# Kernel tuning notes

Hardware: AMD Instinct MI355X
Metric: run time of the kernel (lower is better)

The kernel has to match this reference:

```python
"""Hybrid streaming-encoder trunk: 4 interleaved layers (multi-scale pooling mixer / HGRN2 recurrence),
each followed by an adaLN-modulated SwiGLU FFN, pre-RMSNorm, plain residuals, final RMSNorm.

Inputs:  x (BATCH, SEQ, D_MODEL) float32, c (BATCH, D_MODEL) float32 conditioning vector, plus parameters.
Output:  (BATCH, SEQ, D_MODEL).
"""
import jax, jax.numpy as jnp
from jax import lax

D_MODEL = 2048
BATCH = 2
SEQ = 8192
DEPTH = 4

CHUNK = 64
N_MIXERS = 2
POOL_WINDOWS = (2, 4, 8, 16)
N_POOL_GROUPS = len(POOL_WINDOWS)
POOL_GROUP_DIM = D_MODEL // N_POOL_GROUPS
HGRN_EXPAND = 128
HGRN_HEADS = D_MODEL // HGRN_EXPAND
HGRN_DK = HGRN_EXPAND
HGRN_DV = D_MODEL // HGRN_HEADS
D_FF = -(-8 * D_MODEL // (3 * 256)) * 256
N_MOD = 6
EPS = 1e-6


def rms_norm(x, gain):
    xf = x.astype(jnp.float32)
    y = xf * lax.rsqrt(jnp.mean(xf * xf, axis=-1, keepdims=True) + EPS)
    return (y * gain.astype(jnp.float32)).astype(x.dtype)


def pool_mixer(h, w_group, chan_scale):
    B, S, D = h.shape
    hg = h.astype(jnp.float32).reshape(B, S, N_POOL_GROUPS, POOL_GROUP_DIM)
    cs = jnp.cumsum(hg, axis=1)
    pos = jnp.arange(1, S + 1, dtype=jnp.float32)
    outs = []
    for g, w in enumerate(POOL_WINDOWS):
        csg = cs[:, :, g]
        lo = jnp.concatenate([jnp.zeros((B, w, POOL_GROUP_DIM), jnp.float32), csg[:, :S - w]], axis=1)
        mean = (csg - lo) / jnp.minimum(pos, float(w))[None, :, None]
        outs.append(mean - hg[:, :, g])
    d = jnp.stack(outs, axis=2).astype(h.dtype)
    y = jnp.einsum('bsgc,gcd->bsgd', d, w_group).reshape(B, S, D)
    return y * chan_scale


def hgrn_lower_bounds(lb_params):
    p = jax.nn.softmax(lb_params.astype(jnp.float32), axis=0)
    return jnp.cumsum(p, axis=0) - p[0]


def hgrn2_mixer(h, w_in, w_out, out_norm_gain, lower_bound):
    B, S, D = h.shape
    nc = S // CHUNK
    proj = h @ w_in
    q, f_pre, v, g_out = jnp.split(proj, 4, axis=-1)
    f = lower_bound + (1.0 - lower_bound) * jax.nn.sigmoid(f_pre.astype(jnp.float32))
    log_f = jnp.log(f)
    k = 1.0 - f

    def to_chunks(t, dh):
        return t.astype(jnp.float32).reshape(B, nc, CHUNK, HGRN_HEADS, dh).transpose(1, 0, 3, 2, 4)

    qc = to_chunks(q, HGRN_DK)
    kc = to_chunks(k, HGRN_DK)
    vc = to_chunks(v, HGRN_DV)
    bc = jnp.cumsum(to_chunks(log_f, HGRN_DK), axis=3)
    mask = jnp.tril(jnp.ones((CHUNK, CHUNK), dtype=bool))

    def step(state, xs):
        q_c, k_c, v_c, b_c = xs
        diff = b_c[:, :, :, None, :] - b_c[:, :, None, :, :]
        decay = jnp.exp(jnp.where(mask[:, :, None], diff, -jnp.inf))
        scores = jnp.einsum('bhtd,bhsd,bhtsd->bhts', q_c, k_c, decay)
        o = (jnp.einsum('bhts,bhsv->bhtv', scores, v_c)
             + jnp.einsum('bhtd,bhdv->bhtv', q_c * jnp.exp(b_c), state))
        b_end = b_c[:, :, -1, :]
        state = (state * jnp.exp(b_end)[..., None]
                 + jnp.einsum('bhsd,bhsv->bhdv', k_c * jnp.exp(b_end[:, :, None, :] - b_c), v_c))
        return state, o

    state0 = jnp.zeros((B, HGRN_HEADS, HGRN_DK, HGRN_DV), jnp.float32)
    _, o = lax.scan(step, state0, (qc, kc, vc, bc))
    o = o.transpose(1, 0, 3, 2, 4).reshape(B, S, HGRN_HEADS, HGRN_DV)
    o = o * lax.rsqrt(jnp.mean(o * o, axis=-1, keepdims=True) + EPS)
    o = o.reshape(B, S, D) * out_norm_gain.astype(jnp.float32) * jax.nn.silu(g_out.astype(jnp.float32))
    return o.astype(h.dtype) @ w_out


def swiglu(h, w_in, w_out):
    a, b = jnp.split(h @ w_in, 2, axis=-1)
    return (jax.nn.silu(a) * b) @ w_out


def setup_inputs(seed: int = 0) -> dict:
    key = jax.random.key(seed)
    ks = jax.random.split(key, 16)
    n_pool = (DEPTH + 1) // 2
    n_hgrn = DEPTH // 2
    D, G = D_MODEL, POOL_GROUP_DIM
    nrm = jax.random.normal
    f32 = jnp.float32
    return {
        'x': nrm(ks[0], (BATCH, SEQ, D), f32),
        'c': nrm(ks[1], (BATCH, D), f32),
        'norm_mix_gain': 1.0 + 0.02 * nrm(ks[2], (DEPTH, D), f32),
        'norm_ffn_gain': 1.0 + 0.02 * nrm(ks[3], (DEPTH, D), f32),
        'w_ada': 0.5 * D ** -0.5 * nrm(ks[4], (DEPTH, D, N_MOD * D), f32),
        'b_ada': 0.02 * nrm(ks[5], (DEPTH, N_MOD * D), f32),
        'pool_w': G ** -0.5 * nrm(ks[6], (n_pool, N_POOL_GROUPS, G, G), f32),
        'pool_scale': 1.0 + 0.02 * nrm(ks[7], (n_pool, D), f32),
        'hgrn_w_in': D ** -0.5 * nrm(ks[8], (n_hgrn, D, 4 * D), f32),
        'hgrn_w_out': D ** -0.5 * nrm(ks[9], (n_hgrn, D, D), f32),
        'hgrn_norm_gain': 1.0 + 0.02 * nrm(ks[10], (n_hgrn, D), f32),
        'hgrn_lb': 1.0 + 0.1 * nrm(ks[11], (DEPTH, D), f32),
        'w_ffn_in': D ** -0.5 * nrm(ks[12], (DEPTH, D, 2 * D_FF), f32),
        'w_ffn_out': D_FF ** -0.5 * nrm(ks[13], (DEPTH, D_FF, D), f32),
        'final_gain': 1.0 + 0.02 * nrm(ks[14], (D,), f32),
    }


def reference(x, c, norm_mix_gain, norm_ffn_gain, w_ada, b_ada, pool_w, pool_scale,
              hgrn_w_in, hgrn_w_out, hgrn_norm_gain, hgrn_lb, w_ffn_in, w_ffn_out, final_gain):
    lower_bounds = hgrn_lower_bounds(hgrn_lb)
    cond = jax.nn.silu(c)
    for layer in range(DEPTH):
        mod = cond @ w_ada[layer] + b_ada[layer]
        sh_m, sc_m, g_m, sh_f, sc_f, g_f = jnp.split(mod[:, None, :], N_MOD, axis=-1)
        h = rms_norm(x, norm_mix_gain[layer]) * (1.0 + sc_m) + sh_m
        j = layer // N_MIXERS
        if layer % N_MIXERS == 0:
            y = pool_mixer(h, pool_w[j], pool_scale[j])
        else:
            y = hgrn2_mixer(h, hgrn_w_in[j], hgrn_w_out[j], hgrn_norm_gain[j],
                            lower_bounds[layer].astype(jnp.float32))
        x = x + g_m * y
        h = rms_norm(x, norm_ffn_gain[layer]) * (1.0 + sc_f) + sh_f
        x = x + g_f * swiglu(h, w_ffn_in[layer], w_ffn_out[layer])
    return rms_norm(x, final_gain)
```

## Files before the change

### kernel.hip

```cpp
#include <hip/hip_runtime.h>
#include <cstdio>
#include <cstdint>
namespace pg8 {
#define PG8_LAS __attribute__((address_space(3)))
typedef unsigned short bf16_t;
typedef short bf16x8 __attribute__((ext_vector_type(8)));
typedef float f32x4 __attribute__((ext_vector_type(4)));
typedef unsigned u32x4 __attribute__((ext_vector_type(4)));
constexpr int BM = 256, BK = 64, HALF = 128, HTB = HALF * BK * 2  , STAGE_BYTES = 8 * HTB, NXCD = 8, WGM = 8;

__host__ __device__ __forceinline__ int lds_byte(int r, int c) { const int st = (r >> 4) * 2 + (c >> 5), rr = r & 15, cc = c & 31, ob = rr * 64 + cc * 2; return st * 1024 + (ob ^ (((ob >> 9) & 1) << 5)); }
__host__ __device__ __forceinline__ void stage_rc(int b, int& R, int& C) { const int st = b / 1024, sb = b % 1024, swz = sb ^ (((sb >> 9) & 1) << 5); R = (st >> 1) * 16 + swz / 64; C = (st & 1) * 32 + (swz % 64) / 2; }
__host__ __device__ __forceinline__ int perm32(int rho) { const int n = rho >> 4, i = rho & 15; return 8 * (i >> 2) + 4 * n + (i & 3); }

struct Unit { int pm, pn; };
struct Gemm { const bf16_t* A; const bf16_t* Bt; int lda, ldb, K, agrp_bytes; };

struct StaticOrder {
    int nM, nN, nwg, G, c;
    __host__ __device__ void init(int M, int N, int G_, int c_) { nM = M / BM; nN = N / BM; nwg = nM * nN; G = G_; c = c_; }
    __host__ __device__ bool next(int i, Unit& u) const {
        const long L = (long)i * G + c; if (L >= nwg) return false;
        int wgid = (int)L; { const int q = nwg / NXCD, r = nwg % NXCD, xcd = wgid % NXCD, off = wgid / NXCD; wgid = (xcd < r ? xcd * (q + 1) : r * (q + 1) + (xcd - r) * q) + off; }
        const int nig = WGM * nN, gid = wgid / nig, fm = gid * WGM, gsz = (nM - fm) < WGM ? (nM - fm) : WGM;
// ... 32 lines not shown
#define PG8_WAIT_V(n) do { if (!(XP & 16)) asm volatile("s_waitcnt vmcnt(" #n ")" ::: "memory"); } while (0)
#define PG8_WAIT_L(n) asm volatile("s_waitcnt lgkmcnt(" #n ")" ::: "memory")
#define PG8_BAR __builtin_amdgcn_s_barrier()
#define PG8_SCHED __builtin_amdgcn_sched_barrier(0)
    Unit cur, nxt; int ui = 0;
    if (!S.next(0, cur)) return;
    f32x4 acc[2][2][4][2];
#pragma unroll
    for (int a = 0; a < 2; ++a)
#pragma unroll
        for (int b = 0; b < 2; ++b)
#pragma unroll
            for (int m = 0; m < 4; ++m)
#pragma unroll
                for (int n = 0; n < 2; ++n) acc[a][b][m][n] = (f32x4){0.f, 0.f, 0.f, 0.f};
    bf16x8 At[4][2], B0[2][2], B1[2][2];
    if (XP & 2) { bf16x8 pat; _Pragma("unroll") for (int q = 0; q < 8; ++q) pat[q] = (short)(0x3c00 + ((tid * 37 + q * 11) & 0x3ff));
        _Pragma("unroll") for (int m = 0; m < 4; ++m) _Pragma("unroll") for (int k = 0; k < 2; ++k) At[m][k] = pat;
        _Pragma("unroll") for (int n = 0; n < 2; ++n) _Pragma("unroll") for (int k = 0; k < 2; ++k) { B0[n][k] = pat; B1[n][k] = pat; } }
    unsigned cA = (unsigned)cur.pm * tstepA + (unsigned)(cur.pn >> 1) * g.agrp_bytes, cB = (unsigned)cur.pn * tstepB;
    S.a_ready(cur);
    if constexpr (SP2) {
        PG8_STAGE_B(PG8_SB(0, 0), cB, voffB); PG8_STAGE_B(PG8_SB(0, 1), cB + hstepB, voffB); PG8_STAGE_A(PG8_SA(0, 0), cA, voffA); PG8_STAGE_A(PG8_SA(0, 1), cA + hstepA, voffA);
        if (wr == 1) PG8_BAR;
        PG8_WAIT_V(2); PG8_BAR;
        PG8_STAGE_B(PG8_SB(1, 0), cB + kstep, voffB); PG8_STAGE_A(PG8_SA(1, 0), cA + kstep, voffA); PG8_STAGE_B(PG8_SB(1, 1), cB + hstepB + kstep, voffB);
        PG8_WAIT_V(6); PG8_BAR;
    } else {
        PG8_STAGE_B(PG8_SB(0, 0), cB, voffB); PG8_STAGE_A(PG8_SA(0, 0), cA, voffA); PG8_STAGE_B(PG8_SB(0, 1), cB + hstepB, voffB); PG8_STAGE_A(PG8_SA(0, 1), cA + hstepA, voffA);
        if (wr == 1) PG8_BAR;
        PG8_WAIT_V(4); PG8_BAR;
        PG8_STAGE_B(PG8_SB(1, 0), cB + kstep, voffB); PG8_STAGE_A(PG8_SA(1, 0), cA + kstep, voffA); PG8_STAGE_B(PG8_SB(1, 1), cB + hstepB + kstep, voffB);
        PG8_WAIT_V(6); PG8_BAR;
    }
    for (;;) {
        const bool has_next = S.next(ui + 1, nxt);
        const unsigned nA = has_next ? (unsigned)nxt.pm * tstepA + (unsigned)(nxt.pn >> 1) * g.agrp_bytes : cA, nB = has_next ? (unsigned)nxt.pn * tstepB : cB;
        for (int t = 0; t < nt; t += 2) {
            const bool last = (t == nt - 2);
            const unsigned a1 = cA + (unsigned)(t + 1) * kstep;
            const unsigned a2 = last ? nA : cA + (unsigned)(t + 2) * kstep, b2 = last ? nB : cB + (unsigned)(t + 2) * kstep;
            const unsigned a3 = a2 + kstep, b3 = b2 + kstep;
            if (last && has_next) S.a_ready(nxt);
            if constexpr (SP2) {
            PG8_LDB(B0, 0, 0); PG8_LDB(B1, 0, 1); PG8_SCHED; PG8_LDA(At, 0, 0); PG8_STAGE_A(PG8_SA(1, 1), a1 + hstepA, voffA);
            PG8_WAIT_V(8); PG8_WAIT_L(0); PG8_BAR; PG8_MMA(0, 0, At, B0); PG8_MMA(0, 1, At, B1); PG8_BAR; PG8_SCHED;
// ... 227 lines not shown
        f32x4 a0 = {0.f, 0.f, 0.f, 0.f}, a1 = {0.f, 0.f, 0.f, 0.f};
        for (int k = 0; k < KR; k += 8) {
            f32x4 w[8];
#pragma unroll
            for (int j = 0; j < 8; ++j) w[j] = *(const GAS f32x4*)(W + (size_t)(k + j) * NMOD);
#pragma unroll
            for (int j = 0; j < 8; ++j) { const float c0 = condL[kc * KR + k + j], c1 = condL[D + kc * KR + k + j]; a0 += c0 * w[j]; a1 += c1 * w[j]; }
        }
        *(GAS f32x4*)(part + ((size_t)(kc * DEPTH + l) * 2 + 0) * NMOD + ns * 256 + F.lane * 4) = a0;
        *(GAS f32x4*)(part + ((size_t)(kc * DEPTH + l) * 2 + 1) * NMOD + ns * 256 + F.lane * 4) = a1;
    }
    if (gt < D) {
        const float l0 = F.hlb[gt], l1 = F.hlb[D + gt], l2 = F.hlb[2 * D + gt], l3 = F.hlb[3 * D + gt];
        const float mx = fmaxf(fmaxf(l0, l1), fmaxf(l2, l3));
        const float e0 = __expf(l0 - mx), e1 = __expf(l1 - mx), e2 = __expf(l2 - mx), e3 = __expf(l3 - mx), inv = 1.0f / (e0 + e1 + e2 + e3);
        F.vec[V_LB + gt] = e1 * inv; F.vec[V_LB + D + gt] = (e1 + e2 + e3) * inv;
    }
    float* ss = (float*)(F.ws + WS_SS);
    for (int m = gw; m < M; m += NGW) {
        const GAS f32x4* xr = (const GAS f32x4*)(F.x + (size_t)m * D) + F.lane; float s = 0.f;
#pragma unroll
        for (int j = 0; j < 8; ++j) { const f32x4 v = xr[64 * j]; s += (v.x * v.x + v.y * v.y) + (v.z * v.z + v.w * v.w); }
        s = wave_sum(s);
        if (F.lane < 32) ss[(size_t)m * 32 + F.lane] = (F.lane == 0) ? s : 0.f;
    }
    __syncthreads();
    LAS float* scr = (LAS float*)(F.lds + RING_OFF + F.wave * 16384);
    int itbase = 0;
    for (int j = 0; j < 8; ++j) convert_matrix(F, F.poolw + (size_t)j * PGD * PGD, PGD, PGD, (bf16*)(F.ws + WS_WPOOL) + (size_t)j * PGD * PGD, scr, itbase);
    for (int j = 0; j < 2; ++j) convert_matrix(F, F.hwout + (size_t)j * D * D, D, D, (bf16*)(F.ws + WS_WHOUT) + (size_t)j * D * D, scr, itbase);
    for (int j = 0; j < DEPTH; ++j) convert_matrix(F, F.wfout + (size_t)j * DFF * D, DFF, D, (bf16*)(F.ws + WS_WFOUT) + (size_t)j * DFF * D, scr, itbase);
}
__device__ __forceinline__ void phase_p0b(Frame& F) {
    const int gt = blockIdx.x * (NWAVES * 64) + F.tid;
    if (gt >= DEPTH * 2 * (D / 4) * 6) return;
    const int cq = gt % (D / 4), r = gt / (D / 4), j = r % 6, b = (r / 6) % 2, l = r / 12, col = cq * 4;
    const float* part = (const float*)(F.ws + WS_PART);
    f32x4 s = *(const GAS f32x4*)(F.bada + (size_t)l * NMOD + j * D + col);
    f32x4 pv[KC];
#pragma unroll
    for (int kc = 0; kc < KC; ++kc) pv[kc] = *(const GAS f32x4*)(part + ((size_t)(kc * DEPTH + l) * 2 + b) * NMOD + j * D + col);
#pragma unroll
    for (int kc = 0; kc < KC; ++kc) s += pv[kc];
    const int vo = (l * 2 + b) * D + col;
    if (j == 0) *(GAS f32x4*)(F.vec + V_SHM + vo) = s;
    else if (j == 1) *(GAS f32x4*)(F.vec + V_GM + vo) = *(const GAS f32x4*)(F.gmix + (size_t)l * D + col) * (1.0f + s);
    else if (j == 2) { if ((l & 1) == 0) s = s * *(const GAS f32x4*)(F.pools + (size_t)(l >> 1) * D + col); *(GAS f32x4*)(F.vec + V_GATEM + vo) = s; }
    else if (j == 3) *(GAS f32x4*)(F.vec + V_SHF + vo) = s;
// ... 35 lines not shown
#pragma unroll
        for (int q = 0; q < 2; ++q)
#pragma unroll
            for (int jj = 0; jj < 4; ++jj) { float v = bacc[q][jj]; v += __shfl_xor(v, 1); v += __shfl_xor(v, 2); v += __shfl_xor(v, 4);
                if ((F.lane & 7) == 0) biasv[q * N + n0_dst + (F.lane >> 3) + 8 * jj] = v; }
    }
}
template <bool XF32>
__device__ __forceinline__ void load_x8(const void* xsrc, size_t eoff, float (&v)[8]) {
    if (XF32) { const f32x4 a = *(const GAS f32x4*)((const float*)xsrc + eoff), b = *(const GAS f32x4*)((const float*)xsrc + eoff + 4);
        v[0] = a.x; v[1] = a.y; v[2] = a.z; v[3] = a.w; v[4] = b.x; v[5] = b.y; v[6] = b.z; v[7] = b.w; }
    else { const v4u a = *(const GAS v4u*)((const unsigned short*)xsrc + eoff); const f32x2_t p0 = unph2(a.x), p1 = unph2(a.y), p2 = unph2(a.z), p3 = unph2(a.w);
        v[0] = p0.x; v[1] = p0.y; v[2] = p1.x; v[3] = p1.y; v[4] = p2.x; v[5] = p2.y; v[6] = p3.x; v[7] = p3.y; }
}
template <bool XF32>
__device__ __forceinline__ void phase_poolprep(Frame& F, int layer, const void* xsrc) {
    LAS float* rs = (LAS float*)(F.lds + RING_OFF);
    const float* ss = (const float*)(F.ws + WS_SS);
    bf16* dst = (bf16*)(F.ws + WS_AOP);
    for (int ts = blockIdx.x; ts < M / 64; ts += F.G) {
        const int r0 = ts * 64, b = r0 / SEQ, t0 = r0 % SEQ;
        __syncthreads();
        if (F.tid < 80) { const int row = r0 - 16 + F.tid; float v = 0.f;
            if (t0 - 16 + F.tid >= 0) { float s = 0.f; for (int j = 0; j < 32; ++j) s += ss[(size_t)row * 32 + j]; v = rsqrtf(s * (1.0f / D) + EPS); }
            rs[F.tid] = v; }
        __syncthreads();
        const int half = F.tid >> 8, col = (F.tid & 255) * 8, g = col >> 9, w = 2 << g, rb = r0 + half * 32, tb = t0 + half * 32, ib = 16 + half * 32;
        float gm[8], sh[8], S[8], xv[8];
        { const f32x4 a = *(const GAS f32x4*)(F.vec + V_GM + (layer * 2 + b) * D + col), c = *(const GAS f32x4*)(F.vec + V_GM + (layer * 2 + b) * D + col + 4);
          gm[0] = a.x; gm[1] = a.y; gm[2] = a.z; gm[3] = a.w; gm[4] = c.x; gm[5] = c.y; gm[6] = c.z; gm[7] = c.w; }
        { const f32x4 a = *(const GAS f32x4*)(F.vec + V_SHM + (layer * 2 + b) * D + col), c = *(const GAS f32x4*)(F.vec + V_SHM + (layer * 2 + b) * D + col + 4);
          sh[0] = a.x; sh[1] = a.y; sh[2] = a.z; sh[3] = a.w; sh[4] = c.x; sh[5] = c.y; sh[6] = c.z; sh[7] = c.w; }
#pragma unroll
        for (int e = 0; e < 8; ++e) S[e] = 0.f;
        for (int j = 1; j < w; ++j) { if (tb - j >= 0) { load_x8<XF32>(xsrc, (size_t)(rb - j) * D + col, xv); const float r = rs[ib - j];
#pragma unroll
            for (int e = 0; e < 8; ++e) S[e] += xv[e] * r * gm[e] + sh[e]; } }
#pragma unroll 4
        for (int i = 0; i < 32; ++i) {
            const int t = tb + i;
            load_x8<XF32>(xsrc, (size_t)(rb + i) * D + col, xv);
            const float r = rs[ib + i]; const float inv = __builtin_amdgcn_rcpf((float)((t + 1 < w) ? (t + 1) : w));
            float dv[8];
#pragma unroll
            for (int e = 0; e < 8; ++e) { const float h = xv[e] * r * gm[e] + sh[e]; S[e] += h; dv[e] = S[e] * inv - h; }
            v4u o; o.x = pg8::cvt_pk_bf16(dv[0], dv[1]); o.y = pg8::cvt_pk_bf16(dv[2], dv[3]); o.z = pg8::cvt_pk_bf16(dv[4], dv[5]); o.w = pg8::cvt_pk_bf16(dv[6], dv[7]);
            *(GAS v4u*)(dst + (size_t)(rb + i) * D + col) = o;
// ... 141 lines not shown
            const float rstd = rsqrtf(sq * (1.0f / HD) + EPS);
            const float r0 = oa.x * rstd * ga.x * bflo(cg.x), r1 = oa.y * rstd * ga.y * bfhi(cg.x), r2 = oa.z * rstd * ga.z * bflo(cg.y), r3 = oa.w * rstd * ga.w * bfhi(cg.y);
            const float r4 = ob.x * rstd * gb.x * bflo(cg.z), r5 = ob.y * rstd * gb.y * bfhi(cg.z), r6 = ob.z * rstd * gb.z * bflo(cg.w), r7 = ob.w * rstd * gb.w * bfhi(cg.w);
            v4u wo; wo.x = pg8::cvt_pk_bf16(r0, r1); wo.y = pg8::cvt_pk_bf16(r2, r3); wo.z = pg8::cvt_pk_bf16(r4, r5); wo.w = pg8::cvt_pk_bf16(r6, r7);
            *(GAS v4u*)(O + e0 + (size_t)c * C * D) = wo;
        }
    }
    if (!P2) {
#pragma unroll
        for (int dt = 0; dt < 8; ++dt) *(GAS f32x4*)(Lst + ((((size_t)item * 8 + w) * 8 + dt) * 64 + lane) * 4) = S[dt];
        if (pt == 0) {
#pragma unroll
            for (int e = 0; e < 8; ++e) DT[(size_t)item * HD + pd8 + e] = __expf(btot[e]);
        }
    }
}
__device__ __forceinline__ void phase_final(Frame& F) {
    const int gw = blockIdx.x * NWAVES + F.wave, NGW = F.G * NWAVES;
    const unsigned short* X = (const unsigned short*)(F.ws + WS_X); const float* ss = (const float*)(F.ws + WS_SS);
    v4u nx[4]; float ns = 0.f;
    if (gw < M) {
#pragma unroll
        for (int j = 0; j < 4; ++j) nx[j] = *((const GAS v4u*)(X + (size_t)gw * D) + F.lane + 64 * j);
        ns = (F.lane < 32) ? ss[(size_t)gw * 32 + F.lane] : 0.f; }
    for (int m = gw; m < M; m += NGW) {
        v4u cx[4];
#pragma unroll
        for (int j = 0; j < 4; ++j) cx[j] = nx[j];
        const float cs = ns; const int mn = m + NGW;
        if (mn < M) {
#pragma unroll
            for (int j = 0; j < 4; ++j) nx[j] = *((const GAS v4u*)(X + (size_t)mn * D) + F.lane + 64 * j);
            ns = (F.lane < 32) ? ss[(size_t)mn * 32 + F.lane] : 0.f; }
        const float rstd = rsqrtf(wave_sum(cs) * (1.0f / D) + EPS);
        GAS f32x4* orow = (GAS f32x4*)(F.out + (size_t)m * D) + 2 * F.lane; const GAS f32x4* gr = (const GAS f32x4*)F.fgain + 2 * F.lane;
#pragma unroll
        for (int j = 0; j < 4; ++j) { const f32x2_t p0 = unph2(cx[j].x), p1 = unph2(cx[j].y), p2 = unph2(cx[j].z), p3 = unph2(cx[j].w);
            orow[128 * j] = (f32x4){p0.x, p0.y, p1.x, p1.y} * rstd * gr[128 * j]; orow[128 * j + 1] = (f32x4){p2.x, p2.y, p3.x, p3.y} * rstd * gr[128 * j + 1]; }
    }
}

__device__ __forceinline__ float row_rstd(const float* ss, int row, int fq) {
    const f32x4 a = *(const GAS f32x4*)(ss + (size_t)row * 32 + fq * 8), b = *(const GAS f32x4*)(ss + (size_t)row * 32 + fq * 8 + 4);
    float s = ((a.x + a.y) + (a.z + a.w)) + ((b.x + b.y) + (b.z + b.w));
    s += __shfl_xor(s, 16); s += __shfl_xor(s, 32);
    return rsqrtf(s * (1.0f / D) + EPS);
}
__device__ __forceinline__ void swap8(bool lo, const v4u& a0, const v4u& a1, v4u& s1, v4u& s2) {
    v4u snd, rcv; snd.x = lo ? a1.x : a0.x; snd.y = lo ? a1.y : a0.y; snd.z = lo ? a1.z : a0.z; snd.w = lo ? a1.w : a0.w;
    rcv.x = (unsigned)__builtin_amdgcn_update_dpp(0, (int)snd.x, 0x128, 0xf, 0xf, false); rcv.y = (unsigned)__builtin_amdgcn_update_dpp(0, (int)snd.y, 0x128, 0xf, 0xf, false);
    rcv.z = (unsigned)__builtin_amdgcn_update_dpp(0, (int)snd.z, 0x128, 0xf, 0xf, false); rcv.w = (unsigned)__builtin_amdgcn_update_dpp(0, (int)snd.w, 0x128, 0xf, 0xf, false);
    s1.x = lo ? a0.x : rcv.x; s1.y = lo ? a0.y : rcv.y; s1.z = lo ? a0.z : rcv.z; s1.w = lo ? a0.w : rcv.w;
    s2.x = lo ? rcv.x : a1.x; s2.y = lo ? rcv.y : a1.y; s2.z = lo ? rcv.z : a1.z; s2.w = lo ? rcv.w : a1.w;
}
template <bool XF32, bool WXG = true> struct EpiResid {
    static constexpr bool PERM = true; static constexpr bool BJ32 = true;
    const void* xin; void* xr; bf16* xg; float* ss; const float* gate; const float* gnext;
    __device__ __forceinline__ void operator()(const pg8::f32x4 (&acc)[2][2][4][2], const pg8::Unit& u, int wr, int wc, int fr, int fq) const {
        const int b = u.pm >> 5, row0 = u.pm * 256 + wr * 64 + fr, col0 = u.pn * 256 + wc * 64 + 8 * fq;
        f32x4 gt[2][2], gn[2][2];
#pragma unroll
        for (int bj = 0; bj < 2; ++bj)
#pragma unroll
            for (int n = 0; n < 2; ++n) { gt[bj][n] = *(const GAS f32x4*)(gate + b * D + col0 + bj * 32 + 4 * n); gn[bj][n] = *(const GAS f32x4*)(gnext + b * D + col0 + bj * 32 + 4 * n); }
        const bool lo = fr < 8;
        const int srow = (fr & 7) - fr, scol = lo ? 0 : 32;
#pragma unroll
        for (int ai = 0; ai < 2; ++ai)
#pragma unroll
            for (int m = 0; m < 4; ++m) {
                const int row = row0 + ai * 128 + m * 16; const size_t ro = (size_t)row * D + col0; float sq = 0.f;
                v4u wx[2], wg[2];
#pragma unroll
                for (int bj = 0; bj < 2; ++bj) {
                    f32x4 x0, x1;
                    if (XF32) { x0 = *(const GAS f32x4*)((const float*)xin + ro + bj * 32); x1 = *(const GAS f32x4*)((const float*)xin + ro + bj * 32 + 4); }
                    else { const v4u xb = *(const GAS v4u*)((const unsigned short*)xin + ro + bj * 32); const f32x2_t p0 = unph2(xb.x), p1 = unph2(xb.y), p2 = unph2(xb.z), p3 = unph2(xb.w);
                        x0 = (f32x4){p0.x, p0.y, p1.x, p1.y}; x1 = (f32x4){p2.x, p2.y, p3.x, p3.y}; }
                    const f32x4 v0 = x0 + gt[bj][0] * acc[ai][bj][m][0], v1 = x1 + gt[bj][1] * acc[ai][bj][m][1];
                    wx[bj].x = pkh2(v0.x, v0.y); wx[bj].y = pkh2(v0.z, v0.w); wx[bj].z = pkh2(v1.x, v1.y); wx[bj].w = pkh2(v1.z, v1.w);
                    sq += (v0.x * v0.x + v0.y * v0.y) + (v0.z * v0.z + v0.w * v0.w) + (v1.x * v1.x + v1.y * v1.y) + (v1.z * v1.z + v1.w * v1.w);
                    if (WXG) { const f32x4 g0 = v0 * gn[bj][0], g1 = v1 * gn[bj][1];
                        wg[bj].x = pg8::cvt_pk_bf16(g0.x, g0.y); wg[bj].y = pg8::cvt_pk_bf16(g0.z, g0.w); wg[bj].z = pg8::cvt_pk_bf16(g1.x, g1.y); wg[bj].w = pg8::cvt_pk_bf16(g1.z, g1.w); }
                }
                const size_t so = (size_t)(row + srow) * D + col0 + scol;
                { v4u s1, s2; swap8(lo, wx[0], wx[1], s1, s2);
                    __builtin_nontemporal_store(s1, (GAS v4u*)((unsigned short*)xr + so)); __builtin_nontemporal_store(s2, (GAS v4u*)((unsigned short*)xr + so + 8 * D)); }
                if (WXG) { v4u s1, s2; swap8(lo, wg[0], wg[1], s1, s2); *(GAS v4u*)(xg + so) = s1; *(GAS v4u*)(xg + so + 8 * D) = s2; }
                sq += __shfl_xor(sq, 16); sq += __shfl_xor(sq, 32);
                if (fq == 0) ss[(size_t)row * 32 + u.pn * 4 + wc] = sq;
            }
    }
};
constexpr int RS_OFF = RING_BYTES + 1024;
__device__ __forceinline__ void phase_row_rstd(Frame& F, const float* ss, int pm) {
    if (F.tid < 256) { const float* p = ss + ((size_t)pm * 256 + F.tid) * 32; float s = 0.f;
#pragma unroll
        for (int q = 0; q < 8; ++q) { const f32x4 a = *(const GAS f32x4*)(p + 4 * q); s += (a.x + a.y) + (a.z + a.w); }
        ((LAS float*)(F.lds + RS_OFF))[F.tid] = rsqrtf(s * (1.0f / D) + EPS); }
    __syncthreads();
}
struct EpiSwiglu {
    static constexpr bool PERM = true; static constexpr bool BJ32 = false;
    const LAS float* rs; const float* bias; bf16* hid;
    __device__ __forceinline__ void operator()(const pg8::f32x4 (&acc)[2][2][4][2], const pg8::Unit& u, int wr, int wc, int fr, int fq) const {
        const int b = u.pm >> 5, row0 = u.pm * 256 + wr * 64 + fr, cin = u.pn * 256 + wc * 32 + 8 * fq, cout = u.pn * 128 + wc * 32 + 8 * fq;
        f32x4 bs[2][2];
#pragma unroll
        for (int bj = 0; bj < 2; ++bj)
#pragma unroll
            for (int n = 0; n < 2; ++n) bs[bj][n] = *(const GAS f32x4*)(bias + (size_t)b * NFF2 + cin + bj * 128 + 4 * n);
#pragma unroll
        for (int ai = 0; ai < 2; ++ai)
#pragma unroll
            for (int m = 0; m < 4; ++m) {
                const int row = row0 + ai * 128 + m * 16; const float rstd = rs[ai * 128 + wr * 64 + m * 16 + fr];
                float hv[8];
#pragma unroll
                for (int n = 0; n < 2; ++n) { const f32x4 a = acc[ai][0][m][n] * rstd + bs[0][n], bb = acc[ai][1][m][n] * rstd + bs[1][n];
#pragma unroll
                    for (int e = 0; e < 4; ++e) hv[4 * n + e] = a[e] * sigmoidf_(a[e]) * bb[e]; }
                v4u w; w.x = pg8::cvt_pk_bf16(hv[0], hv[1]); w.y = pg8::cvt_pk_bf16(hv[2], hv[3]); w.z = pg8::cvt_pk_bf16(hv[4], hv[5]); w.w = pg8::cvt_pk_bf16(hv[6], hv[7]);
                *(GAS v4u*)(hid + (size_t)row * DFF + cout) = w;
            }
    }
};
struct EpiProj {
    static constexpr bool PERM = true; static constexpr bool BJ32 = true;
    const LAS float* rs; const float* bias; const float* lb; bf16* out;
    template <int TYP> __device__ __forceinline__ void body(const pg8::f32x4 (&acc)[2][2][4][2], const pg8::Unit& u, int wr, int wc, int fr, int fq) const {
        const int b = u.pm >> 5, row0 = u.pm * 256 + wr * 64 + fr, cin = u.pn * 256 + wc * 64 + 8 * fq, cout = (u.pn & 7) * 256 + wc * 64 + 8 * fq;
        bf16* dst = out + (size_t)TYP * M * D;
        const bool lo = fr < 8; const int srow = (fr & 7) - fr, scol = lo ? 0 : 32;
        f32x4 bs[2][2], lbv[2][2];
#pragma unroll
        for (int bj = 0; bj < 2; ++bj)
#pragma unroll
            for (int n = 0; n < 2; ++n) { bs[bj][n] = *(const GAS f32x4*)(bias + (size_t)b * NPROJ + cin + bj * 32 + 4 * n); lbv[bj][n] = (TYP == 1) ? *(const GAS f32x4*)(lb + cout + bj * 32 + 4 * n) : (f32x4){0.f, 0.f, 0.f, 0.f}; }
#pragma unroll
        for (int ai = 0; ai < 2; ++ai)
#pragma unroll
            for (int m = 0; m < 4; ++m) {
                const int row = row0 + ai * 128 + m * 16; const float rstd = rs[ai * 128 + wr * 64 + m * 16 + fr];
                v4u wq[2];
#pragma unroll
                for (int bj = 0; bj < 2; ++bj) {
                    float r[8];
#pragma unroll
                    for (int n = 0; n < 2; ++n) { const f32x4 v = acc[ai][bj][m][n] * rstd + bs[bj][n];
#pragma unroll
                        for (int e = 0; e < 4; ++e) { float x = v[e];
                            if (TYP == 1) { const float lo = lbv[bj][n][e]; x = __logf(lo + (1.0f - lo) * sigmoidf_(x)); }
                            if (TYP == 3) x = x * sigmoidf_(x);
                            r[4 * n + e] = x; } }
                    wq[bj].x = pg8::cvt_pk_bf16(r[0], r[1]); wq[bj].y = pg8::cvt_pk_bf16(r[2], r[3]); wq[bj].z = pg8::cvt_pk_bf16(r[4], r[5]); wq[bj].w = pg8::cvt_pk_bf16(r[6], r[7]);
                }
                { v4u s1, s2; swap8(lo, wq[0], wq[1], s1, s2); const size_t so = (size_t)(row + srow) * D + cout + scol; *(GAS v4u*)(dst + so) = s1; *(GAS v4u*)(dst + so + 8 * D) = s2; }
            }
    }
    __device__ __forceinline__ void operator()(const pg8::f32x4 (&acc)[2][2][4][2], const pg8::Unit& u, int wr, int wc, int fr, int fq) const {
        const int typ = u.pn >> 3;
        if (typ == 1) body<1>(acc, u, wr, wc, fr, fq); else if (typ == 3) body<3>(acc, u, wr, wc, fr, fq); else if (typ == 0) body<0>(acc, u, wr, wc, fr, fq); else body<2>(acc, u, wr, wc, fr, fq);
    }
};
struct EpiNull {
    static constexpr bool PERM = true; static constexpr bool BJ32 = false;
    float* dummy;
    __device__ __forceinline__ void operator()(const pg8::f32x4 (&acc)[2][2][4][2], const pg8::Unit& u, int wr, int wc, int fr, int fq) const {
        f32x4 s = {0.f, 0.f, 0.f, 0.f};
#pragma unroll
        for (int ai = 0; ai < 2; ++ai)
#pragma unroll
            for (int bj = 0; bj < 2; ++bj)
#pragma unroll
                for (int m = 0; m < 4; ++m)
#pragma unroll
                    for (int n = 0; n < 2; ++n) s += acc[ai][bj][m][n];
        if (s.x + s.y + s.z + s.w == 12345.678f) dummy[(u.pm * 64 + u.pn) * 512 + threadIdx.x] = s.x;
    }
};
#ifndef MK_RX
#define MK_RX 0
#endif
#ifndef MK_XP
#define MK_XP 0
#endif
#ifndef MK_REPEAT_NULL
#define MK_REPEAT_NULL 0
#endif
#ifndef MK_REPEAT
// ... 17 lines not shown
    __device__ bool next(int i, pg8::Unit& u) const {
        if (G != 256 || nM != 64 || nN != 8) return pg8::StaticOrder::next(i, u);
        if (i >= 2) return false;
        const int x = c & 7, off = c >> 3; u.pm = 8 * x + 4 * i + (off & 3); u.pn = off >> 2; return true;
    }
};
template <int l> __device__ __forceinline__ void layer_phases(Frame& F, const Args& args, const XcdBarrier& bar, int lo, int hi) {
#define IN(k) (lo <= (k) && (k) < hi)
#define SEAM(k) do { if (IN(k) && IN((k) + 1)) xcd_barrier(bar, F.wave); } while (0)
#define RUNPH(k, ...) do { if (IN(k)) { F.lane = lane_id(); F.tid = F.wave * 64 + F.lane; if (MK_REPEAT == (k)) { _Pragma("unroll") for (int _r = 0; _r < MK_REPEAT_N; ++_r) { { __VA_ARGS__ } xcd_barrier(bar, F.wave); } } { __VA_ARGS__ } } } while (0)
    unsigned short* X = (unsigned short*)(args.ws + WS_X); bf16* XG = (bf16*)(args.ws + WS_XG); bf16* AOP = (bf16*)(args.ws + WS_AOP); bf16* HID = (bf16*)(args.ws + WS_HID); bf16* PROJ = (bf16*)(args.ws + WS_PROJ);
    float* SS = (float*)(args.ws + WS_SS);
    unsigned short* DX = (unsigned short*)(args.ws + WS_END); bf16* DXG = (bf16*)(args.ws + WS_END + 128 * MiB); float* DSS = (float*)(args.ws + WS_END + 192 * MiB);
    int rep_i = 0; (void)rep_i; (void)DX; (void)DXG; (void)DSS;
    constexpr int pb = 3 + (l >> 1) * 10 + (l & 1) * 4, j = l >> 1;
    constexpr bool pool = (l & 1) == 0;
    constexpr int pf = pool ? pb + 2 : pb + 4;
    const void* xsrc = (l == 0) ? (const void*)F.x : (const void*)X;
    if constexpr (pool) {
        if constexpr (l != 0) { RUNPH(pb, phase_poolprep<false>(F, l, xsrc);); SEAM(pb); }
    } else {
        RUNPH(pb,
            pg8::Gemm g{XG, (const bf16*)(args.ws + WS_WHIN) + (size_t)j * NPROJ * D, D, D, D, 0}; pg8::StaticOrder S; S.init(M, NPROJ, F.G, (int)blockIdx.x);
            { pg8::Unit u0; if (S.next(0, u0)) phase_row_rstd(F, SS, u0.pm); }
            EpiProj E{(const LAS float*)(F.lds + RS_OFF), F.vec + V_BIASP + (size_t)j * 2 * NPROJ, F.vec + V_LB + j * D, PROJ};
            pg8::gemm_phase<EpiProj, pg8::StaticOrder, MK_ALIGN, MK_SP2>(F.lds + RING_OFF, g, S, E, F.wave);
        ); SEAM(pb);
        RUNPH(pb + 1, phase_rec<false>(F, j);); SEAM(pb + 1);
        RUNPH(pb + 2, if (MK_RX != 0 && MK_REPEAT == pb + 2 && rep_i++ < MK_REPEAT_N) phase_rec<true, MK_RX>(F, j); else phase_rec<true>(F, j);); SEAM(pb + 2);
    }
    RUNPH(pf - 1,
        const bool dmy = (MK_REPEAT == pf - 1) && (rep_i++ < MK_REPEAT_N);
        pg8::Gemm g{AOP, pool ? (const bf16*)(args.ws + WS_WPOOL) + (size_t)j * 4 * PGD * PGD : (const bf16*)(args.ws + WS_WHOUT) + (size_t)j * D * D, D, pool ? PGD : D, pool ? PGD : D, pool ? PGD * 2 : 0};
        RowSplitOrder S; S.init(M, D, F.G, (int)blockIdx.x);
        EpiResid<l == 0> E{xsrc, dmy ? DX : X, dmy ? DXG : XG, dmy ? DSS : SS, F.vec + V_GATEM + l * 2 * D, F.vec + V_GF + l * 2 * D};
        pg8::gemm_phase<EpiResid<l == 0>, RowSplitOrder, MK_ALIGN, MK_SP2>(F.lds + RING_OFF, g, S, E, F.wave);
    ); SEAM(pf - 1);
    RUNPH(pf,
        pg8::Gemm g{XG, (const bf16*)(args.ws + WS_WFIN) + (size_t)l * NFF2 * D, D, D, D, 0}; pg8::StaticOrder S; S.init(M, NFF2, F.G, (int)blockIdx.x);
        { pg8::Unit u0; if (S.next(0, u0)) phase_row_rstd(F, SS, u0.pm); }
        if (MK_REPEAT_NULL && MK_REPEAT == pf && rep_i++ < MK_REPEAT_N) { EpiNull E0{DSS}; pg8::gemm_phase<EpiNull, pg8::StaticOrder, MK_ALIGN, MK_SP2, MK_XP>(F.lds + RING_OFF, g, S, E0, F.wave); }
        else {
        EpiSwiglu E{(const LAS float*)(F.lds + RS_OFF), F.vec + V_BIASF + (size_t)l * 2 * NFF2, HID};
        pg8::gemm_phase<EpiSwiglu, pg8::StaticOrder, MK_ALIGN, MK_SP2>(F.lds + RING_OFF, g, S, E, F.wave); }
    ); SEAM(pf);
    RUNPH(pf + 1,
        const bool dmy = (MK_REPEAT == pf + 1) && (rep_i++ < MK_REPEAT_N);
        pg8::Gemm g{HID, (const bf16*)(args.ws + WS_WFOUT) + (size_t)l * D * DFF, DFF, DFF, DFF, 0}; RowSplitOrder S; S.init(M, D, F.G, (int)blockIdx.x);
        EpiResid<false, pool> E{X, dmy ? DX : X, dmy ? DXG : XG, dmy ? DSS : SS, F.vec + V_GATEF + l * 2 * D, F.vec + V_GM + ((l + 1) & 3) * 2 * D};
        pg8::gemm_phase<EpiResid<false, pool>, RowSplitOrder, MK_ALIGN, MK_SP2>(F.lds + RING_OFF, g, S, E, F.wave);
    ); SEAM(pf + 1);
#undef RUNPH
#undef IN
#undef SEAM
}
__global__ void __launch_bounds__(NWAVES * 64, 2) mk_fwd(Args args) {
    extern __shared__ __attribute__((aligned(16))) unsigned char lds[];
    Frame F;
    F.lds = (LAS unsigned char*)lds;
    F.tid = threadIdx.x; F.lane = F.tid & 63; F.wave = __builtin_amdgcn_readfirstlane(F.tid >> 6); F.G = gridDim.x;
    F.x = args.in[0]; F.c = args.in[1]; F.gmix = args.in[2]; F.gffn = args.in[3]; F.wada = args.in[4]; F.bada = args.in[5]; F.poolw = args.in[6]; F.pools = args.in[7];
    F.hwin = args.in[8]; F.hwout = args.in[9]; F.hgain = args.in[10]; F.hlb = args.in[11]; F.wfin = args.in[12]; F.wfout = args.in[13]; F.fgain = args.in[14];
    F.out = args.out; F.ws = args.ws; F.vec = (float*)(args.ws + WS_VEC);
    volatile LAS unsigned* MISC = (volatile LAS unsigned*)(F.lds + MISC_OFF);
    for (int u = F.tid; u < (LDS_BYTES - LDSCTL_OFF) / 4; u += NWAVES * 64) ((LAS unsigned*)(F.lds + LDSCTL_OFF))[u] = 0u;
    __syncthreads();
// ... 42 lines not shown
```

Measured before the change: 5.913 ms.

## Overlap row-rstd fill with GEMM prologue, transpose sum-of-squares layout, prefetch residual loads

The per-row sum-of-squares partials move from a row-major [M][32] layout to a column-major [32][M] layout, so epilogue writes and rstd reads are coalesced across rows. The row-rstd computation that fed the projection and SwiGLU GEMMs is dropped from a separate pre-phase with its own barrier and now runs through an after_stage hook issued right after the first stage loads, so it overlaps outstanding memory traffic. The residual epilogue software-pipelines its input loads two steps ahead and batches the ss stores. This relies on the later GEMM barriers to make the LDS rs values visible before the epilogue reads them. It also adds an explicit zeroing pass for the unused partial columns.

```diff
diff --git a/kernel.hip b/kernel.hip
--- a/kernel.hip
+++ b/kernel.hip
@@ -78,6 +78,7 @@
     S.a_ready(cur);
     if constexpr (SP2) {
         PG8_STAGE_B(PG8_SB(0, 0), cB, voffB); PG8_STAGE_B(PG8_SB(0, 1), cB + hstepB, voffB); PG8_STAGE_A(PG8_SA(0, 0), cA, voffA); PG8_STAGE_A(PG8_SA(0, 1), cA + hstepA, voffA);
+        E.after_stage(tid, cur);
         if (wr == 1) PG8_BAR;
         PG8_WAIT_V(2); PG8_BAR;
         PG8_STAGE_B(PG8_SB(1, 0), cB + kstep, voffB); PG8_STAGE_A(PG8_SA(1, 0), cA + kstep, voffA); PG8_STAGE_B(PG8_SB(1, 1), cB + hstepB + kstep, voffB);
@@ -351,8 +352,9 @@
 #pragma unroll
         for (int j = 0; j < 8; ++j) { const f32x4 v = xr[64 * j]; s += (v.x * v.x + v.y * v.y) + (v.z * v.z + v.w * v.w); }
         s = wave_sum(s);
-        if (F.lane < 32) ss[(size_t)m * 32 + F.lane] = (F.lane == 0) ? s : 0.f;
-    }
+        if (F.lane == 0) ss[m] = s;
+    }
+    for (int i = gt; i < 31 * (M / 4); i += F.G * NWAVES * 64) ((GAS f32x4*)(ss + M))[i] = (f32x4){0.f, 0.f, 0.f, 0.f};
     __syncthreads();
     LAS float* scr = (LAS float*)(F.lds + RING_OFF + F.wave * 16384);
     int itbase = 0;
@@ -434,7 +436,7 @@
         const int r0 = ts * 64, b = r0 / SEQ, t0 = r0 % SEQ;
         __syncthreads();
         if (F.tid < 80) { const int row = r0 - 16 + F.tid; float v = 0.f;
-            if (t0 - 16 + F.tid >= 0) { float s = 0.f; for (int j = 0; j < 32; ++j) s += ss[(size_t)row * 32 + j]; v = rsqrtf(s * (1.0f / D) + EPS); }
+            if (t0 - 16 + F.tid >= 0) { float s = 0.f; for (int j = 0; j < 32; ++j) s += ss[(size_t)j * M + row]; v = rsqrtf(s * (1.0f / D) + EPS); }
             rs[F.tid] = v; }
         __syncthreads();
         const int half = F.tid >> 8, col = (F.tid & 255) * 8, g = col >> 9, w = 2 << g, rb = r0 + half * 32, tb = t0 + half * 32, ib = 16 + half * 32;
@@ -622,7 +624,7 @@
     if (gw < M) {
 #pragma unroll
         for (int j = 0; j < 4; ++j) nx[j] = *((const GAS v4u*)(X + (size_t)gw * D) + F.lane + 64 * j);
-        ns = (F.lane < 32) ? ss[(size_t)gw * 32 + F.lane] : 0.f; }
+        ns = (F.lane < 32) ? ss[(size_t)F.lane * M + gw] : 0.f; }
     for (int m = gw; m < M; m += NGW) {
         v4u cx[4];
 #pragma unroll
@@ -631,7 +633,7 @@
         if (mn < M) {
 #pragma unroll
             for (int j = 0; j < 4; ++j) nx[j] = *((const GAS v4u*)(X + (size_t)mn * D) + F.lane + 64 * j);
-            ns = (F.lane < 32) ? ss[(size_t)mn * 32 + F.lane] : 0.f; }
+            ns = (F.lane < 32) ? ss[(size_t)F.lane * M + mn] : 0.f; }
         const float rstd = rsqrtf(wave_sum(cs) * (1.0f / D) + EPS);
         GAS f32x4* orow = (GAS f32x4*)(F.out + (size_t)m * D) + 2 * F.lane; const GAS f32x4* gr = (const GAS f32x4*)F.fgain + 2 * F.lane;
 #pragma unroll
@@ -640,12 +642,6 @@
     }
 }
 
-__device__ __forceinline__ float row_rstd(const float* ss, int row, int fq) {
-    const f32x4 a = *(const GAS f32x4*)(ss + (size_t)row * 32 + fq * 8), b = *(const GAS f32x4*)(ss + (size_t)row * 32 + fq * 8 + 4);
-    float s = ((a.x + a.y) + (a.z + a.w)) + ((b.x + b.y) + (b.z + b.w));
-    s += __shfl_xor(s, 16); s += __shfl_xor(s, 32);
-    return rsqrtf(s * (1.0f / D) + EPS);
-}
 __device__ __forceinline__ void swap8(bool lo, const v4u& a0, const v4u& a1, v4u& s1, v4u& s2) {
     v4u snd, rcv; snd.x = lo ? a1.x : a0.x; snd.y = lo ? a1.y : a0.y; snd.z = lo ? a1.z : a0.z; snd.w = lo ? a1.w : a0.w;
     rcv.x = (unsigned)__builtin_amdgcn_update_dpp(0, (int)snd.x, 0x128, 0xf, 0xf, false); rcv.y = (unsigned)__builtin_amdgcn_update_dpp(0, (int)snd.y, 0x128, 0xf, 0xf, false);
@@ -655,6 +651,7 @@
 }
 template <bool XF32, bool WXG = true> struct EpiResid {
     static constexpr bool PERM = true; static constexpr bool BJ32 = true;
+    __device__ __forceinline__ void after_stage(int, const pg8::Unit&) const {}
     const void* xin; void* xr; bf16* xg; float* ss; const float* gate; const float* gnext;
     __device__ __forceinline__ void operator()(const pg8::f32x4 (&acc)[2][2][4][2], const pg8::Unit& u, int wr, int wc, int fr, int fq) const {
         const int b = u.pm >> 5, row0 = u.pm * 256 + wr * 64 + fr, col0 = u.pn * 256 + wc * 64 + 8 * fq;
@@ -665,44 +662,63 @@
             for (int n = 0; n < 2; ++n) { gt[bj][n] = *(const GAS f32x4*)(gate + b * D + col0 + bj * 32 + 4 * n); gn[bj][n] = *(const GAS f32x4*)(gnext + b * D + col0 + bj * 32 + 4 * n); }
         const bool lo = fr < 8;
         const int srow = (fr & 7) - fr, scol = lo ? 0 : 32;
-#pragma unroll
-        for (int ai = 0; ai < 2; ++ai)
-#pragma unroll
-            for (int m = 0; m < 4; ++m) {
-                const int row = row0 + ai * 128 + m * 16; const size_t ro = (size_t)row * D + col0; float sq = 0.f;
-                v4u wx[2], wg[2];
-#pragma unroll
-                for (int bj = 0; bj < 2; ++bj) {
-                    f32x4 x0, x1;
-                    if (XF32) { x0 = *(const GAS f32x4*)((const float*)xin + ro + bj * 32); x1 = *(const GAS f32x4*)((const float*)xin + ro + bj * 32 + 4); }
-                    else { const v4u xb = *(const GAS v4u*)((const unsigned short*)xin + ro + bj * 32); const f32x2_t p0 = unph2(xb.x), p1 = unph2(xb.y), p2 = unph2(xb.z), p3 = unph2(xb.w);
-                        x0 = (f32x4){p0.x, p0.y, p1.x, p1.y}; x1 = (f32x4){p2.x, p2.y, p3.x, p3.y}; }
-                    const f32x4 v0 = x0 + gt[bj][0] * acc[ai][bj][m][0], v1 = x1 + gt[bj][1] * acc[ai][bj][m][1];
-                    wx[bj].x = pkh2(v0.x, v0.y); wx[bj].y = pkh2(v0.z, v0.w); wx[bj].z = pkh2(v1.x, v1.y); wx[bj].w = pkh2(v1.z, v1.w);
-                    sq += (v0.x * v0.x + v0.y * v0.y) + (v0.z * v0.z + v0.w * v0.w) + (v1.x * v1.x + v1.y * v1.y) + (v1.z * v1.z + v1.w * v1.w);
-                    if (WXG) { const f32x4 g0 = v0 * gn[bj][0], g1 = v1 * gn[bj][1];
-                        wg[bj].x = pg8::cvt_pk_bf16(g0.x, g0.y); wg[bj].y = pg8::cvt_pk_bf16(g0.z, g0.w); wg[bj].z = pg8::cvt_pk_bf16(g1.x, g1.y); wg[bj].w = pg8::cvt_pk_bf16(g1.z, g1.w); }
-                }
-                const size_t so = (size_t)(row + srow) * D + col0 + scol;
-                { v4u s1, s2; swap8(lo, wx[0], wx[1], s1, s2);
-                    __builtin_nontemporal_store(s1, (GAS v4u*)((unsigned short*)xr + so)); __builtin_nontemporal_store(s2, (GAS v4u*)((unsigned short*)xr + so + 8 * D)); }
-                if (WXG) { v4u s1, s2; swap8(lo, wg[0], wg[1], s1, s2); *(GAS v4u*)(xg + so) = s1; *(GAS v4u*)(xg + so + 8 * D) = s2; }
-                sq += __shfl_xor(sq, 16); sq += __shfl_xor(sq, 32);
-                if (fq == 0) ss[(size_t)row * 32 + u.pn * 4 + wc] = sq;
+        struct Raw { v4u h[2]; f32x4 f[2][2]; };
+        auto ld = [&](int s, Raw& r) { const size_t ro = (size_t)(row0 + (s >> 2) * 128 + (s & 3) * 16) * D + col0;
+#pragma unroll
+            for (int bj = 0; bj < 2; ++bj) { if (XF32) { r.f[bj][0] = *(const GAS f32x4*)((const float*)xin + ro + bj * 32); r.f[bj][1] = *(const GAS f32x4*)((const float*)xin + ro + bj * 32 + 4); }
+                                             else r.h[bj] = *(const GAS v4u*)((const unsigned short*)xin + ro + bj * 32); } };
+        Raw cur, nxt, nx2; ld(0, nxt); ld(1, nx2);
+        float sqv[8];
+#pragma unroll
+        for (int s = 0; s < 8; ++s) {
+            const int ai = s >> 2, m = s & 3;
+            cur = nxt; nxt = nx2; if (s < 6) ld(s + 2, nx2);
+            asm volatile("" ::: "memory");
+            const int row = row0 + ai * 128 + m * 16; float sq = 0.f;
+            v4u wx[2], wg[2];
+#pragma unroll
+            for (int bj = 0; bj < 2; ++bj) {
+                f32x4 x0, x1;
+                if (XF32) { x0 = cur.f[bj][0]; x1 = cur.f[bj][1]; }
+                else { const v4u xb = cur.h[bj]; const f32x2_t p0 = unph2(xb.x), p1 = unph2(xb.y), p2 = unph2(xb.z), p3 = unph2(xb.w);
+                    x0 = (f32x4){p0.x, p0.y, p1.x, p1.y}; x1 = (f32x4){p2.x, p2.y, p3.x, p3.y}; }
+                const f32x4 v0 = x0 + gt[bj][0] * acc[ai][bj][m][0], v1 = x1 + gt[bj][1] * acc[ai][bj][m][1];
+                wx[bj].x = pkh2(v0.x, v0.y); wx[bj].y = pkh2(v0.z, v0.w); wx[bj].z = pkh2(v1.x, v1.y); wx[bj].w = pkh2(v1.z, v1.w);
+                sq += (v0.x * v0.x + v0.y * v0.y) + (v0.z * v0.z + v0.w * v0.w) + (v1.x * v1.x + v1.y * v1.y) + (v1.z * v1.z + v1.w * v1.w);
+                if (WXG) { const f32x4 g0 = v0 * gn[bj][0], g1 = v1 * gn[bj][1];
+                    wg[bj].x = pg8::cvt_pk_bf16(g0.x, g0.y); wg[bj].y = pg8::cvt_pk_bf16(g0.z, g0.w); wg[bj].z = pg8::cvt_pk_bf16(g1.x, g1.y); wg[bj].w = pg8::cvt_pk_bf16(g1.z, g1.w); }
             }
+            const size_t so = (size_t)(row + srow) * D + col0 + scol;
+            { v4u s1, s2; swap8(lo, wx[0], wx[1], s1, s2);
+                __builtin_nontemporal_store(s1, (GAS v4u*)((unsigned short*)xr + so)); __builtin_nontemporal_store(s2, (GAS v4u*)((unsigned short*)xr + so + 8 * D)); }
+            if (WXG) { v4u s1, s2; swap8(lo, wg[0], wg[1], s1, s2); *(GAS v4u*)(xg + so) = s1; *(GAS v4u*)(xg + so + 8 * D) = s2; }
+            sq += __shfl_xor(sq, 16); sq += __shfl_xor(sq, 32);
+            sqv[s] = sq;
+        }
+        if (fq == 0) {
+#pragma unroll
+            for (int s = 0; s < 8; ++s) ss[(size_t)(u.pn * 4 + wc) * M + row0 + (s >> 2) * 128 + (s & 3) * 16] = sqv[s];
+        }
     }
 };
 constexpr int RS_OFF = RING_BYTES + 1024;
+__device__ __forceinline__ void row_rstd_fill(LAS float* rs, const float* ss, int pm, int tid) {
+    if (tid < 256) { const float* p = ss + (size_t)pm * 256 + tid; float s = 0.f;
+#pragma unroll
+        for (int q = 0; q < 8; ++q) s += (p[(size_t)(4 * q) * M] + p[(size_t)(4 * q + 1) * M]) + (p[(size_t)(4 * q + 2) * M] + p[(size_t)(4 * q + 3) * M]);
+        rs[tid] = rsqrtf(s * (1.0f / D) + EPS); }
+}
 __device__ __forceinline__ void phase_row_rstd(Frame& F, const float* ss, int pm) {
-    if (F.tid < 256) { const float* p = ss + ((size_t)pm * 256 + F.tid) * 32; float s = 0.f;
-#pragma unroll
-        for (int q = 0; q < 8; ++q) { const f32x4 a = *(const GAS f32x4*)(p + 4 * q); s += (a.x + a.y) + (a.z + a.w); }
+    if (F.tid < 256) { const float* p = ss + (size_t)pm * 256 + F.tid; float s = 0.f;
+#pragma unroll
+        for (int q = 0; q < 8; ++q) s += (p[(size_t)(4 * q) * M] + p[(size_t)(4 * q + 1) * M]) + (p[(size_t)(4 * q + 2) * M] + p[(size_t)(4 * q + 3) * M]);
         ((LAS float*)(F.lds + RS_OFF))[F.tid] = rsqrtf(s * (1.0f / D) + EPS); }
     __syncthreads();
 }
 struct EpiSwiglu {
     static constexpr bool PERM = true; static constexpr bool BJ32 = false;
-    const LAS float* rs; const float* bias; bf16* hid;
+    const LAS float* rs; const float* bias; bf16* hid; const float* ssq;
+    __device__ __forceinline__ void after_stage(int tid, const pg8::Unit& u) const { row_rstd_fill((LAS float*)rs, ssq, u.pm, tid); }
     __device__ __forceinline__ void operator()(const pg8::f32x4 (&acc)[2][2][4][2], const pg8::Unit& u, int wr, int wc, int fr, int fq) const {
         const int b = u.pm >> 5, row0 = u.pm * 256 + wr * 64 + fr, cin = u.pn * 256 + wc * 32 + 8 * fq, cout = u.pn * 128 + wc * 32 + 8 * fq;
         f32x4 bs[2][2];
@@ -727,7 +743,8 @@
 };
 struct EpiProj {
     static constexpr bool PERM = true; static constexpr bool BJ32 = true;
-    const LAS float* rs; const float* bias; const float* lb; bf16* out;
+    const LAS float* rs; const float* bias; const float* lb; bf16* out; const float* ssq;
+    __device__ __forceinline__ void after_stage(int tid, const pg8::Unit& u) const { row_rstd_fill((LAS float*)rs, ssq, u.pm, tid); }
     template <int TYP> __device__ __forceinline__ void body(const pg8::f32x4 (&acc)[2][2][4][2], const pg8::Unit& u, int wr, int wc, int fr, int fq) const {
         const int b = u.pm >> 5, row0 = u.pm * 256 + wr * 64 + fr, cin = u.pn * 256 + wc * 64 + 8 * fq, cout = (u.pn & 7) * 256 + wc * 64 + 8 * fq;
         bf16* dst = out + (size_t)TYP * M * D;
@@ -766,6 +783,7 @@
 struct EpiNull {
     static constexpr bool PERM = true; static constexpr bool BJ32 = false;
     float* dummy;
+    __device__ __forceinline__ void after_stage(int, const pg8::Unit&) const {}
     __device__ __forceinline__ void operator()(const pg8::f32x4 (&acc)[2][2][4][2], const pg8::Unit& u, int wr, int wc, int fr, int fq) const {
         f32x4 s = {0.f, 0.f, 0.f, 0.f};
 #pragma unroll
@@ -829,8 +847,7 @@
     } else {
         RUNPH(pb,
             pg8::Gemm g{XG, (const bf16*)(args.ws + WS_WHIN) + (size_t)j * NPROJ * D, D, D, D, 0}; pg8::StaticOrder S; S.init(M, NPROJ, F.G, (int)blockIdx.x);
-            { pg8::Unit u0; if (S.next(0, u0)) phase_row_rstd(F, SS, u0.pm); }
-            EpiProj E{(const LAS float*)(F.lds + RS_OFF), F.vec + V_BIASP + (size_t)j * 2 * NPROJ, F.vec + V_LB + j * D, PROJ};
+            EpiProj E{(const LAS float*)(F.lds + RS_OFF), F.vec + V_BIASP + (size_t)j * 2 * NPROJ, F.vec + V_LB + j * D, PROJ, SS};
             pg8::gemm_phase<EpiProj, pg8::StaticOrder, MK_ALIGN, MK_SP2>(F.lds + RING_OFF, g, S, E, F.wave);
         ); SEAM(pb);
         RUNPH(pb + 1, phase_rec<false>(F, j);); SEAM(pb + 1);
@@ -845,10 +862,9 @@
     ); SEAM(pf - 1);
     RUNPH(pf,
         pg8::Gemm g{XG, (const bf16*)(args.ws + WS_WFIN) + (size_t)l * NFF2 * D, D, D, D, 0}; pg8::StaticOrder S; S.init(M, NFF2, F.G, (int)blockIdx.x);
-        { pg8::Unit u0; if (S.next(0, u0)) phase_row_rstd(F, SS, u0.pm); }
         if (MK_REPEAT_NULL && MK_REPEAT == pf && rep_i++ < MK_REPEAT_N) { EpiNull E0{DSS}; pg8::gemm_phase<EpiNull, pg8::StaticOrder, MK_ALIGN, MK_SP2, MK_XP>(F.lds + RING_OFF, g, S, E0, F.wave); }
         else {
-        EpiSwiglu E{(const LAS float*)(F.lds + RS_OFF), F.vec + V_BIASF + (size_t)l * 2 * NFF2, HID};
+        EpiSwiglu E{(const LAS float*)(F.lds + RS_OFF), F.vec + V_BIASF + (size_t)l * 2 * NFF2, HID, SS};
         pg8::gemm_phase<EpiSwiglu, pg8::StaticOrder, MK_ALIGN, MK_SP2>(F.lds + RING_OFF, g, S, E, F.wave); }
     ); SEAM(pf);
     RUNPH(pf + 1,
```

Result: no change. 5.895 ms (-0.3%).
